# Optimization experiments

Hardware: AMD Instinct MI355X
Metric: run time of the kernel (lower is better)

The kernel has to match this reference:

```python
"""One layer of a hybrid autoregressive decoder trunk with parallel head groups (Hymba-style).

Input  x: (BATCH, SEQ, D_MODEL) float32.  Output: (BATCH, SEQ, D_MODEL).
Layer:  h = RMSNorm(x); ONE combined input projection whose columns are split between
  mixer A: gated DeltaNet (causal short conv on q/k/v, L2-normed q/k, per-head decay and beta,
           chunked delta rule, gated per-head RMSNorm output)
  mixer B: LongNet-style dilated sliding-window attention, (window, dilation) in
           (128,1),(512,4),(2048,16); keys gathered by stride, branch outputs merged with
           weights given by their softmax denominators; NoPE.
  concat(A, B) -> ONE output projection -> residual add;
  RMSNorm -> gated MLP with causal depthwise conv (width 3) between up-projection and SiLU gate
  -> residual add.  Final RMSNorm.
"""
import math
import jax, jax.numpy as jnp
from jax import lax

D_MODEL = 1024
BATCH = 8
SEQ = 2048
DEPTH = 1

GDN_HEADS = 4
GDN_HEAD_DIM = 128
GDN_WIDTH = GDN_HEADS * GDN_HEAD_DIM
GDN_CONV = 4
GDN_CHUNK = 64
DIL_HEADS = 8
DIL_HEAD_DIM = 64
DIL_WIDTH = DIL_HEADS * DIL_HEAD_DIM
DIL_PATTERNS = ((128, 1), (512, 4), (2048, 16))
BAND_BLOCK = 128
MIX_WIDTH = GDN_WIDTH + DIL_WIDTH
IN_COLS = 3 * GDN_WIDTH + GDN_WIDTH + 2 * GDN_HEADS + 3 * DIL_WIDTH
D_FF = 2816
FFN_CONV = 3
EPS = 1e-6


def rmsnorm(x, w):
    xf = x.astype(jnp.float32)
    y = xf * lax.rsqrt(jnp.mean(xf * xf, axis=-1, keepdims=True) + EPS)
    return (y * w.astype(jnp.float32)).astype(x.dtype)


def l2norm(x):
    return x * lax.rsqrt(jnp.sum(x * x, axis=-1, keepdims=True) + EPS)


def causal_dwconv(x, w):
    K = w.shape[0]
    S = x.shape[1]
    xp = jnp.pad(x, ((0, 0), (K - 1, 0), (0, 0)))
    out = xp[:, 0:S, :] * w[0]
    for i in range(1, K):
        out = out + xp[:, i:i + S, :] * w[i]
    return out


def gated_delta_rule(q, k, v, g, beta):
    """Chunked gated delta rule.  q,k: (B,S,H,Dk), v: (B,S,H,Dv), g (log decay), beta: (B,S,H).
    S_t = a_t (I - b_t k_t k_t^T) S_{t-1} + b_t k_t v_t^T ; o_t = S_t^T q_t  (S: Dk x Dv)."""
    B, S, H, Dk = q.shape
    Dv = v.shape[-1]
    C = GDN_CHUNK
    nc = S // C

    def chunk_vec(t):
        return t.reshape(B, nc, C, H, t.shape[-1]).transpose(1, 0, 3, 2, 4)

    def chunk_sc(t):
        return t.reshape(B, nc, C, H).transpose(1, 0, 3, 2)

    qc, kc, vc = chunk_vec(q), chunk_vec(k), chunk_vec(v)
    bc = chunk_sc(beta)
    gc = jnp.cumsum(chunk_sc(g), axis=-1)
    idx = jnp.arange(C)
    incl = idx[:, None] >= idx[None, :]
    strict = idx[:, None] > idx[None, :]
    diff = gc[..., :, None] - gc[..., None, :]
    dec_incl = jnp.where(incl, jnp.exp(jnp.where(incl, diff, 0.0)), 0.0)
    dec_strict = jnp.where(strict, dec_incl, 0.0)
    kk = jnp.einsum('nbhtd,nbhjd->nbhtj', kc, kc)
    lmat = dec_strict * kk * bc[..., None, :]
    gam = jnp.exp(gc)[..., None]
    rhs = jnp.concatenate([vc, gam * kc], axis=-1)
    sol = lax.linalg.triangular_solve(lmat, rhs, left_side=True, lower=True, unit_diagonal=True)
    u_v, w_k = sol[..., :Dv], sol[..., Dv:]
    attn = dec_incl * jnp.einsum('nbhtd,nbhjd->nbhtj', qc, kc) * bc[..., None, :]
    q_dec = gam * qc
    k_end = kc * (jnp.exp(gc[..., -1:] - gc) * bc)[..., None]
    g_end = jnp.exp(gc[..., -1])

    def step(state, xs):
        uv, wk, qd, at, ke, ge = xs
        u = uv - jnp.einsum('bhck,bhkv->bhcv', wk, state)
        o = jnp.einsum('bhck,bhkv->bhcv', qd, state) + jnp.einsum('bhcj,bhjv->bhcv', at, u)
        state = ge[..., None, None] * state + jnp.einsum('bhck,bhcv->bhkv', ke, u)
        return state, o

    s0 = jnp.zeros((B, H, Dk, Dv), jnp.float32)
    _, o = lax.scan(step, s0, (u_v, w_k, q_dec, attn, k_end, g_end))
    return o.transpose(1, 0, 3, 2, 4).reshape(B, S, H, Dv)


def band_attention(q, k, v, n_back):
    """Causal banded attention over a (strided) subsequence: query l sees keys l-n_back..l.
    q,k,v: (..., L, Dh) float32 (q pre-scaled).  Returns unnormalised num, denominator, max."""
    L, Dh = q.shape[-2], q.shape[-1]
    nb = -(-L // BAND_BLOCK)
    pad = nb * BAND_BLOCK - L
    padcfg = [(0, 0)] * (q.ndim - 2) + [(0, pad), (0, 0)]
    lead = q.shape[:-2]

    def blocks(t):
        return jnp.pad(t, padcfg).reshape(*lead, nb, BAND_BLOCK, Dh)

    qb, kb, vb = blocks(q), blocks(k), blocks(v)

    def with_prev(t):
        prev = jnp.concatenate([jnp.zeros_like(t[..., :1, :, :]), t[..., :-1, :, :]], axis=-3)
        return jnp.concatenate([prev, t], axis=-2)

    kk, vv = with_prev(kb), with_prev(vb)
    s = jnp.einsum('...nqd,...nkd->...nqk', qb, kk)
    blk = jnp.arange(nb)[:, None, None] * BAND_BLOCK
    qpos = blk + jnp.arange(BAND_BLOCK)[None, :, None]
    kpos = blk - BAND_BLOCK + jnp.arange(2 * BAND_BLOCK)[None, None, :]
    dist = qpos - kpos
    valid = (dist >= 0) & (dist <= n_back) & (kpos >= 0)
    s = jnp.where(valid, s, -jnp.inf)
    m = jnp.max(s, axis=-1)
    p = jnp.exp(s - m[..., None])
    den = jnp.sum(p, axis=-1)
    num = jnp.einsum('...nqk,...nkd->...nqd', p, vv)
    num = num.reshape(*lead, nb * BAND_BLOCK, Dh)[..., :L, :]
    den = den.reshape(*lead, nb * BAND_BLOCK)[..., :L]
    m = m.reshape(*lead, nb * BAND_BLOCK)[..., :L]
    return num, den, m


def dilated_attention(q, k, v):
    """q,k,v: (B,S,H,Dh).  Each (window, dilation) branch attends to t, t-d, ..., t-window;
    branches merged by their softmax denominators.  Returns (B,S,H*Dh) float32."""
    B, S, H, Dh = q.shape
    qf = q.astype(jnp.float32).transpose(0, 2, 1, 3) * (Dh ** -0.5)
    kf = k.astype(jnp.float32).transpose(0, 2, 1, 3)
    vf = v.astype(jnp.float32).transpose(0, 2, 1, 3)
    nums, dens, ms = [], [], []
    for window, dil in DIL_PATTERNS:
        L = S // dil

        def stride(t):
            return t.reshape(B, H, L, dil, Dh).transpose(0, 1, 3, 2, 4)

        num, den, m = band_attention(stride(qf), stride(kf), stride(vf), window // dil)
        nums.append(num.transpose(0, 1, 3, 2, 4).reshape(B, H, S, Dh))
        dens.append(den.transpose(0, 1, 3, 2).reshape(B, H, S))
        ms.append(m.transpose(0, 1, 3, 2).reshape(B, H, S))
    m_all = jnp.maximum(jnp.maximum(ms[0], ms[1]), ms[2])
    wts = [jnp.exp(mi - m_all) for mi in ms]
    num_tot = wts[0][..., None] * nums[0] + wts[1][..., None] * nums[1] + wts[2][..., None] * nums[2]
    den_tot = wts[0] * dens[0] + wts[1] * dens[1] + wts[2] * dens[2]
    out = num_tot / den_tot[..., None]
    return out.transpose(0, 2, 1, 3).reshape(B, S, H * Dh)


def hybrid_layer(x, norm1_w, w_in, conv_qkv_w, a_log, dt_bias, gdn_norm_w, w_out,
                 norm2_w, w_up, ffn_conv_w, w_down):
    B, S, _ = x.shape
    h = rmsnorm(x, norm1_w)
    proj = h @ w_in
    o1 = 3 * GDN_WIDTH
    o2 = o1 + GDN_WIDTH
    o3 = o2 + GDN_HEADS
    o4 = o3 + GDN_HEADS
    qkv_a, z_a, b_a, a_a, qkv_b = (proj[..., :o1], proj[..., o1:o2], proj[..., o2:o3],
                                   proj[..., o3:o4], proj[..., o4:])
    qkv_a = jax.nn.silu(causal_dwconv(qkv_a, conv_qkv_w)).astype(jnp.float32)
    qa = qkv_a[..., :GDN_WIDTH].reshape(B, S, GDN_HEADS, GDN_HEAD_DIM)
    ka = qkv_a[..., GDN_WIDTH:2 * GDN_WIDTH].reshape(B, S, GDN_HEADS, GDN_HEAD_DIM)
    va = qkv_a[..., 2 * GDN_WIDTH:].reshape(B, S, GDN_HEADS, GDN_HEAD_DIM)
    qa = l2norm(qa) * (GDN_HEAD_DIM ** -0.5)
    ka = l2norm(ka)
    beta = jax.nn.sigmoid(b_a.astype(jnp.float32))
    g = -jnp.exp(a_log.astype(jnp.float32)) * jax.nn.softplus(
        a_a.astype(jnp.float32) + dt_bias.astype(jnp.float32))
    o_a = gated_delta_rule(qa, ka, va, g, beta)
    z = z_a.astype(jnp.float32).reshape(B, S, GDN_HEADS, GDN_HEAD_DIM)
    o_a = (rmsnorm(o_a, gdn_norm_w) * jax.nn.silu(z)).reshape(B, S, GDN_WIDTH).astype(x.dtype)
    qb = qkv_b[..., :DIL_WIDTH].reshape(B, S, DIL_HEADS, DIL_HEAD_DIM)
    kb = qkv_b[..., DIL_WIDTH:2 * DIL_WIDTH].reshape(B, S, DIL_HEADS, DIL_HEAD_DIM)
    vb = qkv_b[..., 2 * DIL_WIDTH:].reshape(B, S, DIL_HEADS, DIL_HEAD_DIM)
    o_b = dilated_attention(qb, kb, vb).astype(x.dtype)
    x = x + jnp.concatenate([o_a, o_b], axis=-1) @ w_out
    h = rmsnorm(x, norm2_w)
    u = causal_dwconv(h @ w_up, ffn_conv_w)
    gate, up = u[..., :D_FF], u[..., D_FF:]
    x = x + (jax.nn.silu(gate) * up) @ w_down
    return x


def setup_inputs(seed: int = 0) -> dict:
    key = jax.random.key(seed)
    ks = jax.random.split(key, 14)
    f32 = jnp.float32
    x = jax.random.normal(ks[0], (BATCH, SEQ, D_MODEL), f32)
    norm1_w = 1.0 + 0.02 * jax.random.normal(ks[1], (DEPTH, D_MODEL), f32)
    w_in = jax.random.normal(ks[2], (DEPTH, D_MODEL, IN_COLS), f32) * D_MODEL ** -0.5
    conv_qkv_w = jax.random.normal(ks[3], (DEPTH, GDN_CONV, 3 * GDN_WIDTH), f32) * GDN_CONV ** -0.5
    a_log = jnp.log(jax.random.uniform(ks[4], (DEPTH, GDN_HEADS), f32, 1.0, 16.0))
    dt = jnp.exp(jax.random.uniform(ks[5], (DEPTH, GDN_HEADS), f32, math.log(1e-3), math.log(1e-1)))
    dt_bias = dt + jnp.log(-jnp.expm1(-dt))
    gdn_norm_w = 1.0 + 0.02 * jax.random.normal(ks[6], (DEPTH, GDN_HEAD_DIM), f32)
    w_out = jax.random.normal(ks[7], (DEPTH, MIX_WIDTH, D_MODEL), f32) * MIX_WIDTH ** -0.5
    norm2_w = 1.0 + 0.02 * jax.random.normal(ks[8], (DEPTH, D_MODEL), f32)
    w_up = jax.random.normal(ks[9], (DEPTH, D_MODEL, 2 * D_FF), f32) * D_MODEL ** -0.5
    ffn_conv_w = jax.random.normal(ks[10], (DEPTH, FFN_CONV, 2 * D_FF), f32) * FFN_CONV ** -0.5
    w_down = jax.random.normal(ks[11], (DEPTH, D_FF, D_MODEL), f32) * D_FF ** -0.5
    final_norm_w = 1.0 + 0.02 * jax.random.normal(ks[12], (D_MODEL,), f32)
    return {"x": x, "norm1_w": norm1_w, "w_in": w_in, "conv_qkv_w": conv_qkv_w,
            "a_log": a_log, "dt_bias": dt_bias, "gdn_norm_w": gdn_norm_w, "w_out": w_out,
            "norm2_w": norm2_w, "w_up": w_up, "ffn_conv_w": ffn_conv_w, "w_down": w_down,
            "final_norm_w": final_norm_w}


def reference(x, norm1_w, w_in, conv_qkv_w, a_log, dt_bias, gdn_norm_w, w_out,
              norm2_w, w_up, ffn_conv_w, w_down, final_norm_w):
    for l in range(DEPTH):
        x = hybrid_layer(x, norm1_w[l], w_in[l], conv_qkv_w[l], a_log[l], dt_bias[l],
                         gdn_norm_w[l], w_out[l], norm2_w[l], w_up[l], ffn_conv_w[l], w_down[l])
    return rmsnorm(x, final_norm_w)
```

## Files before the change

kernel.hip:

```cpp
#include <hip/hip_runtime.h>
#include <hip/hip_cooperative_groups.h>
#include <cstdio>
#include <cstdint>
namespace cg = cooperative_groups;
namespace pg8 {
#define PG8_LAS __attribute__((address_space(3)))
typedef unsigned short bf16_t;
typedef short bf16x8 __attribute__((ext_vector_type(8)));
typedef float f32x4 __attribute__((ext_vector_type(4)));
typedef unsigned u32x4 __attribute__((ext_vector_type(4)));
constexpr int BM = 256, BK = 64, HALF = 128, HTB = HALF * BK * 2  , STAGE_BYTES = 8 * HTB, NXCD = 8, WGM = 8;

__host__ __device__ __forceinline__ int lds_byte(int r, int c) { const int st = (r >> 4) * 2 + (c >> 5), rr = r & 15, cc = c & 31, ob = rr * 64 + cc * 2; return st * 1024 + (ob ^ (((ob >> 9) & 1) << 5)); }
__host__ __device__ __forceinline__ void stage_rc(int b, int& R, int& C) { const int st = b / 1024, sb = b % 1024, swz = sb ^ (((sb >> 9) & 1) << 5); R = (st >> 1) * 16 + swz / 64; C = (st & 1) * 32 + (swz % 64) / 2; }
__host__ __device__ __forceinline__ int perm32(int rho) { const int n = rho >> 4, i = rho & 15; return 8 * (i >> 2) + 4 * n + (i & 3); }

struct Unit { int pm, pn; };
struct Gemm { const bf16_t* A; const bf16_t* Bt; int M, N, K; };

struct StaticOrder {
    int nM, nN, nwg, G, c;
    __host__ __device__ __forceinline__ void init(int M, int N, int G_, int c_) { nM = M / BM; nN = N / BM; nwg = nM * nN; G = G_; c = c_; }
    __host__ __device__ __forceinline__ bool next(int i, Unit& u) const {
        const long L = (long)i * G + c; if (L >= nwg) return false;
        int wgid = (int)L; { const int q = nwg / NXCD, r = nwg % NXCD, xcd = wgid % NXCD, off = wgid / NXCD; wgid = (xcd < r ? xcd * (q + 1) : r * (q + 1) + (xcd - r) * q) + off; }
        const int nig = WGM * nN, gid = wgid / nig, fm = gid * WGM, gsz = (nM - fm) < WGM ? (nM - fm) : WGM;
        u.pm = fm + ((wgid % nig) % gsz); u.pn = (wgid % nig) / gsz; return true;
    }
    __device__ __forceinline__ void a_ready(const Unit&) const {}
    __device__ __forceinline__ void done(const Unit&) const {}
};

__device__ __forceinline__ unsigned cvt_pk_bf16(float lo, float hi) { unsigned r; asm volatile("v_cvt_pk_bf16_f32 %0, %1, %2" : "=v"(r) : "v"(lo), "v"(hi)); return r; }
constexpr float RMS_EPS = 1e-6f;
struct EpiBf16S {
    static constexpr bool PERM = true, AFTER_DRAIN = false;
    bf16_t* O; int ldc; const float* ssq;
    __device__ __forceinline__ void operator()(const f32x4 (&acc)[2][2][4][2], const Unit& u, int wr, int wc, int fr, int fq) const {
        const int row0 = u.pm * BM + wr * 64 + fr; const int col0 = u.pn * BM + wc * 32 + 8 * fq;
#pragma unroll
        for (int ai = 0; ai < 2; ++ai)
#pragma unroll
            for (int m = 0; m < 4; ++m) { const int row = row0 + ai * HALF + m * 16; bf16_t* rowp = O + (size_t)row * ldc + col0;
                const float sc = ssq ? rsqrtf(ssq[row] * (1.0f / 1024.0f) + RMS_EPS) : 1.0f;
#pragma unroll
                for (int bj = 0; bj < 2; ++bj) { const f32x4 v0 = acc[ai][bj][m][0] * sc, v1 = acc[ai][bj][m][1] * sc;
                    u32x4 w; w.x = cvt_pk_bf16(v0[0], v0[1]); w.y = cvt_pk_bf16(v0[2], v0[3]); w.z = cvt_pk_bf16(v1[0], v1[1]); w.w = cvt_pk_bf16(v1[2], v1[3]);
                    *(u32x4*)(rowp + bj * HALF) = w; } }
    }
};
struct EpiResid {
    static constexpr bool PERM = false, AFTER_DRAIN = false;
    const float* base; float* out; bf16_t* xb; float* ssq; int ldc;
    __device__ __forceinline__ void operator()(const f32x4 (&acc)[2][2][4][2], const Unit& u, int wr, int wc, int fr, int fq) const {
        typedef unsigned u32x2v __attribute__((ext_vector_type(2)));
        const int col0 = u.pn * BM + wc * 32 + 4 * fq;
#pragma unroll
        for (int ai = 0; ai < 2; ++ai) {
            f32x4 bv[4][2][2];
#pragma unroll
            for (int m = 0; m < 4; ++m) { const size_t off = (size_t)(u.pm * BM + ai * HALF + wr * 64 + m * 16 + fr) * ldc + col0;
#pragma unroll
                for (int bj = 0; bj < 2; ++bj)
#pragma unroll
                    for (int n = 0; n < 2; ++n) bv[m][bj][n] = *(const f32x4*)(base + off + bj * HALF + n * 16); }
#pragma unroll
            for (int m = 0; m < 4; ++m) { const int row = u.pm * BM + ai * HALF + wr * 64 + m * 16 + fr; const size_t off = (size_t)row * ldc + col0; float s = 0.f;
#pragma unroll
                for (int bj = 0; bj < 2; ++bj)
#pragma unroll
                    for (int n = 0; n < 2; ++n) { const f32x4 v = acc[ai][bj][m][n] + bv[m][bj][n];
                        if (out) *(f32x4*)(out + off + bj * HALF + n * 16) = v; s += (v[0] * v[0] + v[1] * v[1]) + (v[2] * v[2] + v[3] * v[3]);
                        if (xb) { u32x2v w; w.x = cvt_pk_bf16(v[0], v[1]); w.y = cvt_pk_bf16(v[2], v[3]); *(u32x2v*)(xb + off + bj * HALF + n * 16) = w; } }
                if (ssq) { s += __shfl_xor(s, 16); s += __shfl_xor(s, 32); if (fq == 0) atomicAdd(ssq + row, s); } }
            asm volatile("" ::: "memory");
        }
    }
};

__device__ __forceinline__ float dpp_ror1(float v) { return __builtin_bit_cast(float, __builtin_amdgcn_update_dpp(0, __builtin_bit_cast(int, v), 0x121, 0xf, 0xf, false)); }
__device__ __forceinline__ float dpp_ror2(float v) { return __builtin_bit_cast(float, __builtin_amdgcn_update_dpp(0, __builtin_bit_cast(int, v), 0x122, 0xf, 0xf, false)); }
struct EpiConvGate {
    static constexpr bool PERM = true, AFTER_DRAIN = false;
    static constexpr size_t CG_SSQ = (1u << 20) + 768 * 1024, CG_ACT = (size_t)148 << 20, CG_YH = (size_t)236 << 20, CG_UPART = (size_t)240 << 20;
    unsigned char* ws; const float* fw; PG8_LAS unsigned char* ldsb;
    __device__ __forceinline__ void operator()(f32x4 (&acc)[2][2][4][2], const Unit& u, int wr, int wc, int fr0, int fq0) const {
        int fr = fr0, fq = fq0; asm volatile("" : "+v"(fr), "+v"(fq));
        bf16_t* ACT = (bf16_t*)(ws + CG_ACT); const float* ssq = (const float*)(ws + CG_SSQ); float* YH = (float*)(ws + CG_YH); float* UPART = (float*)(ws + CG_UPART);
        PG8_LAS float* halo = (PG8_LAS float*)(ldsb + STAGE_BYTES);
        int cl = wc * 32 + 8 * fq;
        int ch = u.pn * 128 + cl;
        if (fr >= 14) {
#pragma unroll
            for (int ai = 0; ai < 2; ++ai) { const float sc = rsqrtf(ssq[u.pm * BM + ai * HALF + wr * 64 + 48 + fr] * (1.0f / 1024.0f) + RMS_EPS);
#pragma unroll
                for (int bj = 0; bj < 2; ++bj)
#pragma unroll
                    for (int n = 0; n < 2; ++n) { const f32x4 v = acc[ai][bj][3][n] * sc; *(PG8_LAS f32x4*)(halo + (((wr * 2 + ai) * 2 + (fr - 14)) * 256 + bj * 128 + cl + 4 * n)) = v;
                        if (ai == 1 && wr == 1) *(f32x4*)(YH + ((size_t)(u.pm * 22 + u.pn) * 2 + (fr - 14)) * 256 + bj * 128 + cl + 4 * n) = v; } }
        }
        asm volatile("s_waitcnt lgkmcnt(0)" ::: "memory"); __builtin_amdgcn_s_barrier(); asm volatile("" ::: "memory");
        typedef unsigned u32x2v __attribute__((ext_vector_type(2)));
#pragma unroll 1
        for (int n = 0; n < 2; ++n) {
            asm volatile("" : "+v"(fr), "+v"(fq));
            cl = wc * 32 + 8 * fq; ch = u.pn * 128 + cl;
            f32x4 w[3][2];
#pragma unroll
            for (int i = 0; i < 3; ++i)
#pragma unroll
                for (int bj = 0; bj < 2; ++bj) w[i][bj] = *(const f32x4*)(fw + (size_t)i * 5632 + bj * 2816 + ch + 4 * n);
#pragma unroll
            for (int ai = 0; ai < 2; ++ai) {
                const bool top = (ai == 0 && wr == 0);
                const int pblk = (ai == 0) ? 0 : (wr == 0 ? 2 : 1);
                f32x4 q1[2], q2[2];
#pragma unroll
                for (int bj = 0; bj < 2; ++bj) { const f32x4 pv = top ? (f32x4){0.f, 0.f, 0.f, 0.f} : *(const PG8_LAS f32x4*)(halo + ((pblk * 2 + (fr & 1)) * 256 + bj * 128 + cl + 4 * n));
#pragma unroll
                    for (int k = 0; k < 4; ++k) { q1[bj][k] = dpp_ror1(pv[k]); q2[bj][k] = dpp_ror2(pv[k]); } }
#pragma unroll
                for (int m = 0; m < 4; ++m) {
                    const int row = u.pm * BM + ai * HALF + wr * 64 + m * 16 + fr; const float sc = rsqrtf(ssq[row] * (1.0f / 1024.0f) + RMS_EPS);
                    f32x4 cu[2];
#pragma unroll
                    for (int bj = 0; bj < 2; ++bj) { const f32x4 ya = (n == 0) ? acc[ai][bj][m][0] : acc[ai][bj][m][1];
#pragma unroll
                        for (int k = 0; k < 4; ++k) { const float y = ya[k] * sc;
                            const float a1 = dpp_ror1(y), a2 = dpp_ror2(y);
                            const float p1 = (fr == 0) ? q1[bj][k] : a1, p2 = (fr < 2) ? q2[bj][k] : a2;
                            cu[bj][k] = w[2][bj][k] * y + w[1][bj][k] * p1 + w[0][bj][k] * p2; q1[bj][k] = a1; q2[bj][k] = a2; } }
                    if (top && m == 0 && fr < 2 && (u.pm & 7) != 0) {
#pragma unroll
                        for (int bj = 0; bj < 2; ++bj) *(f32x4*)(UPART + ((size_t)(u.pm * 22 + u.pn) * 2 + fr) * 256 + bj * 128 + cl + 4 * n) = cu[bj];
                    }
                    u32x2v o;
#define PG8_SG(k_) (cu[0][k_] * __builtin_amdgcn_rcpf(1.0f + __expf(-cu[0][k_])) * cu[1][k_])
                    o.x = cvt_pk_bf16(PG8_SG(0), PG8_SG(1)); o.y = cvt_pk_bf16(PG8_SG(2), PG8_SG(3));
#undef PG8_SG
                    *(u32x2v*)(ACT + (size_t)row * 2816 + ch + 4 * n) = o;
                    asm volatile("" ::: "memory");
                }
            }
        }
        asm volatile("s_waitcnt lgkmcnt(0)" ::: "memory"); __builtin_amdgcn_s_barrier(); asm volatile("" ::: "memory");
    }
};

struct EpiResidNorm {
    static constexpr bool PERM = false, AFTER_DRAIN = false;
    const bf16_t* base; float* out; float* ssq2; unsigned* cnt; const float* fnw; int ldc;
    __device__ __forceinline__ void operator()(f32x4 (&acc)[2][2][4][2], const Unit& u, int wr, int wc, int fr, int fq) const {
        typedef unsigned u32x2v __attribute__((ext_vector_type(2)));
        const int col0 = u.pn * BM + wc * 32 + 4 * fq;
#pragma unroll
        for (int ai = 0; ai < 2; ++ai) {
            u32x2v bv[4][2][2];
#pragma unroll
            for (int m = 0; m < 4; ++m) { const size_t off = (size_t)(u.pm * BM + ai * HALF + wr * 64 + m * 16 + fr) * ldc + col0;
#pragma unroll
                for (int bj = 0; bj < 2; ++bj)
#pragma unroll
                    for (int n = 0; n < 2; ++n) bv[m][bj][n] = *(const u32x2v*)(base + off + bj * HALF + n * 16); }
#pragma unroll
            for (int m = 0; m < 4; ++m) { const int row = u.pm * BM + ai * HALF + wr * 64 + m * 16 + fr; float s = 0.f;
#pragma unroll
                for (int bj = 0; bj < 2; ++bj)
#pragma unroll
                    for (int n = 0; n < 2; ++n) { const u32x2v bw = bv[m][bj][n]; const f32x4 v = acc[ai][bj][m][n] + (f32x4){__uint_as_float(bw.x << 16), __uint_as_float(bw.x & 0xffff0000u), __uint_as_float(bw.y << 16), __uint_as_float(bw.y & 0xffff0000u)}; acc[ai][bj][m][n] = v; s += (v[0] * v[0] + v[1] * v[1]) + (v[2] * v[2] + v[3] * v[3]); }
                s += __shfl_xor(s, 16); s += __shfl_xor(s, 32);
                if (fq == 0) (void)__hip_atomic_fetch_add(ssq2 + row, s, __ATOMIC_RELAXED, __HIP_MEMORY_SCOPE_AGENT); }
            asm volatile("" ::: "memory");
        }
        asm volatile("s_waitcnt vmcnt(0)" ::: "memory"); __builtin_amdgcn_s_barrier(); asm volatile("" ::: "memory");
        if (wr == 0 && wc == 0 && fr == 0 && fq == 0) {
            __builtin_amdgcn_fence(__ATOMIC_RELEASE, "agent"); asm volatile("s_waitcnt vmcnt(0)" ::: "memory");
            (void)__hip_atomic_fetch_add(cnt + 16 * u.pm, 1u, __ATOMIC_RELAXED, __HIP_MEMORY_SCOPE_AGENT);
            unsigned sp = 0;
            while (__hip_atomic_load(cnt + 16 * u.pm, __ATOMIC_RELAXED, __HIP_MEMORY_SCOPE_AGENT) < 4u) { __builtin_amdgcn_s_sleep(1); if (++sp > (1u << 22)) break; }
            __builtin_amdgcn_fence(__ATOMIC_ACQUIRE, "agent"); asm volatile("s_waitcnt vmcnt(0)" ::: "memory");
        }
        __builtin_amdgcn_s_barrier(); asm volatile("" ::: "memory");
        f32x4 nw[2][2];
#pragma unroll
        for (int bj = 0; bj < 2; ++bj)
#pragma unroll
            for (int n = 0; n < 2; ++n) nw[bj][n] = *(const f32x4*)(fnw + col0 + bj * HALF + n * 16);
#pragma unroll
        for (int ai = 0; ai < 2; ++ai)
#pragma unroll
            for (int m = 0; m < 4; ++m) { const int row = u.pm * BM + ai * HALF + wr * 64 + m * 16 + fr; const size_t off = (size_t)row * ldc + col0;
                const float rstd = rsqrtf(__hip_atomic_load(ssq2 + row, __ATOMIC_RELAXED, __HIP_MEMORY_SCOPE_AGENT) * (1.0f / 1024.0f) + RMS_EPS);
#pragma unroll
                for (int bj = 0; bj < 2; ++bj)
#pragma unroll
                    for (int n = 0; n < 2; ++n) { const f32x4 v = acc[ai][bj][m][n]; *(f32x4*)(out + off + bj * HALF + n * 16) = (f32x4){v[0] * rstd * nw[bj][n][0], v[1] * rstd * nw[bj][n][1], v[2] * rstd * nw[bj][n][2], v[3] * rstd * nw[bj][n][3]}; } }
    }
};
template <class Epi, class Sched, bool ALIGN_EPI = false, bool SP2 = false>
__device__ __forceinline__ void gemm_phase(PG8_LAS unsigned char* lds, const Gemm g, const Sched& S, const Epi& E) {
    const int tid = threadIdx.x, wid = __builtin_amdgcn_readfirstlane(tid >> 6), lane = tid & 63, wr = wid >> 2, wc = wid & 3, fr = lane & 15, fq = lane >> 4;
    const int K = g.K, nt = K / BK;
    unsigned voffA[2], voffB[2];
#pragma unroll
    for (int i = 0; i < 2; ++i) { int R, C; stage_rc(tid * 16 + i * 8192, R, C); const int Rb = Epi::PERM ? ((R & ~31) + perm32(R & 31)) : R;
        voffA[i] = (unsigned)(R * K + C) * 2u; voffB[i] = (unsigned)(Rb * K + C) * 2u; }
    const size_t kstep = (size_t)(BK * 2);
    const size_t hstep = (size_t)HALF * K * 2;
    const size_t tstep = 2 * hstep;
    const unsigned ldsw = (unsigned)wid * 1024u;
    const int aoff = lds_byte(wr * 64 + fr, fq * 8), boff = lds_byte(wc * 32 + fr, fq * 8);
#define PG8_SA(b, h) (((b) * 2 + (h)) * HTB)
#define PG8_SB(b, h) ((4 + (b) * 2 + (h)) * HTB)
#define PG8_STAGE(bufoff, gbase, voff) do { _Pragma("unroll") for (int _i = 0; _i < 2; ++_i) \
        __builtin_amdgcn_global_load_lds((const unsigned*)((const char*)(gbase) + (voff)[_i]), (PG8_LAS unsigned*)(lds + (bufoff) + ldsw + _i * 8192), 16, 0, 0); } while (0)
#define PG8_LDA(dst, b, h) do { _Pragma("unroll") for (int m = 0; m < 4; ++m) _Pragma("unroll") for (int k = 0; k < 2; ++k) dst[m][k] = *(const PG8_LAS bf16x8*)(lds + PG8_SA(b, h) + aoff + m * 2048 + k * 1024); } while (0)
#define PG8_LDB(dst, b, h) do { _Pragma("unroll") for (int n = 0; n < 2; ++n) _Pragma("unroll") for (int k = 0; k < 2; ++k) dst[n][k] = *(const PG8_LAS bf16x8*)(lds + PG8_SB(b, h) + boff + n * 2048 + k * 1024); } while (0)
#define PG8_MMA(ai, bj, At, Bt) do { __builtin_amdgcn_s_setprio(1); _Pragma("unroll") for (int m = 0; m < 4; ++m) _Pragma("unroll") for (int n = 0; n < 2; ++n) _Pragma("unroll") for (int k = 0; k < 2; ++k) \
        acc[ai][bj][m][n] = __builtin_amdgcn_mfma_f32_16x16x32_bf16(Bt[n][k], At[m][k], acc[ai][bj][m][n], 0, 0, 0); __builtin_amdgcn_s_setprio(0); } while (0)
#define PG8_WAIT_V(n) asm volatile("s_waitcnt vmcnt(" #n ")" ::: "memory")
#define PG8_WAIT_L(n) asm volatile("s_waitcnt lgkmcnt(" #n ")" ::: "memory")
#define PG8_BAR __builtin_amdgcn_s_barrier()
#define PG8_SCHED __builtin_amdgcn_sched_barrier(0)
    Unit cur, nxt; int ui = 0;
    if (!S.next(0, cur)) return;
// ... 405 lines not shown
#pragma unroll
                for (int kk = 0; kk < 4; ++kk) xi = __builtin_amdgcn_mfma_f32_16x16x4f32(Ti[(I * 16 + fr) * 20 + 4 * fq + kk], acc[kk], xi, 0, 0, 0);
                X[I] = xi;
                if (isv) { v2u w; w.x = pk2(xi[0], xi[1]); w.y = pk2(xi[2], xi[3]); *(v2u*)(UVF + (size_t)task * 16384 + (size_t)((C * 4 + I) * 64 + lane) * 8) = w; }
                else {
#pragma unroll
                    for (int e2 = 0; e2 < 4; ++e2) WKs[(16 * I + 4 * fq + e2) * 136 + col] = (bf16)(pk2(xi[e2], 0.f) & 0xffffu); }
            }
        }
        __syncthreads();
        for (int q = tid; q < 1024; q += NTHR) { const int blk = q >> 6, l2 = q & 63, i = l2 & 15, f = l2 >> 4, mb = blk >> 2, ks = blk & 3, t = 16 * mb + i;
            const v2u p0 = *(const LAS v2u*)(WKs + t * 136 + 32 * ks + 4 * f), p1 = *(const LAS v2u*)(WKs + t * 136 + 32 * ks + 16 + 4 * f);
            *(v4u*)(gops + q * 16) = (v4u){p0.x, p0.y, p1.x, p1.y}; }
        __syncthreads();
    }
}

__device__ __forceinline__ bf16x8 pack8(const f32x4 a, const f32x4 b) {
    v4u w; w.x = pk2(a[0], a[1]); w.y = pk2(a[2], a[3]); w.z = pk2(b[0], b[1]); w.w = pk2(b[2], b[3]); return __builtin_bit_cast(bf16x8, w);
}
__device__ __forceinline__ void gdn_scan(const Args& A, LAS unsigned char* lds, int bh, int tid, int lane, int wave) {
    const int b = bh >> 2, h = bh & 3, fr = lane & 15, fq = lane >> 4, vs = wave;
    const unsigned char* gops = (const unsigned char*)A.out + (size_t)bh * 32 * GOPS_CHUNK;
    const unsigned char* uvf = A.ws + WS_XN + (size_t)bh * 32 * 16384; const float* GE = (const float*)(A.ws + WS_GE) + bh * 32;
    float* Op = (float*)(A.ws + WS_OA) + ((size_t)b * SEQ + 4 * fq) * GW + h * 128 + 16 * vs + fr;
    f32x4 S[8];
#pragma unroll
    for (int i = 0; i < 8; ++i) S[i] = (f32x4){0.f, 0.f, 0.f, 0.f};
    const float gev = GE[lane & 31];
#define SCAN_DMA(chunk, bufoff) do { _Pragma("unroll") for (int i_ = 0; i_ < 9; ++i_) { const int p_ = wave + 8 * i_; \
        const unsigned char* s_ = (p_ < 56) ? (gops + (size_t)(chunk) * GOPS_CHUNK + p_ * 1024) : (uvf + (size_t)(chunk) * 16384 + (p_ - 56) * 1024); \
        __builtin_amdgcn_global_load_lds((const unsigned*)(s_ + lane * 16), (LAS unsigned*)(lds + (bufoff) + p_ * 1024), 16, 0, 0); } } while (0)
    SCAN_DMA(0, 0); SCAN_DMA(1, SCAN_BUF);
    asm volatile("s_waitcnt vmcnt(0)" ::: "memory"); __syncthreads();
#pragma unroll 1
    for (int n = 0; n < 32; ++n) {
        const LAS unsigned char* cur = lds + (n & 1) * SCAN_BUF;
        const float ge = __builtin_bit_cast(float, __builtin_amdgcn_readlane(__builtin_bit_cast(int, gev), n));
        bf16x8 Sb[4];
#pragma unroll
        for (int ks = 0; ks < 4; ++ks) Sb[ks] = pack8(S[2 * ks], S[2 * ks + 1]);
        f32x4 u[4];
#pragma unroll
        for (int mb = 0; mb < 4; ++mb) { f32x4 p = (f32x4){0.f, 0.f, 0.f, 0.f};
#pragma unroll
            for (int ks = 0; ks < 4; ++ks) p = __builtin_amdgcn_mfma_f32_16x16x32_bf16(*(const LAS bf16x8*)(cur + ((mb * 4 + ks) * 64 + lane) * 16), Sb[ks], p, 0, 0, 0);
            const v2u uw = *(const LAS v2u*)(cur + GOPS_CHUNK + ((vs * 4 + mb) * 64 + lane) * 8);
            u[mb] = (f32x4){bflo(uw.x) - p[0], bfhi(uw.x) - p[1], bflo(uw.y) - p[2], bfhi(uw.y) - p[3]}; }
        bf16x8 ub[2]; ub[0] = pack8(u[0], u[1]); ub[1] = pack8(u[2], u[3]);
        f32x4 o[4];
#pragma unroll
        for (int mb = 0; mb < 4; ++mb) { f32x4 acc = (f32x4){0.f, 0.f, 0.f, 0.f};
#pragma unroll
            for (int ks = 0; ks < 4; ++ks) acc = __builtin_amdgcn_mfma_f32_16x16x32_bf16(*(const LAS bf16x8*)(cur + 16384 + ((mb * 4 + ks) * 64 + lane) * 16), Sb[ks], acc, 0, 0, 0);
#pragma unroll
            for (int ks2 = 0; ks2 < 2; ++ks2) if (ks2 <= (mb >> 1)) acc = __builtin_amdgcn_mfma_f32_16x16x32_bf16(*(const LAS bf16x8*)(cur + 32768 + ((mb * 2 + ks2) * 64 + lane) * 16), ub[ks2], acc, 0, 0, 0);
            o[mb] = acc; }
#pragma unroll
        for (int dkb = 0; dkb < 8; ++dkb) { f32x4 acc = S[dkb] * ge;
#pragma unroll
            for (int ks2 = 0; ks2 < 2; ++ks2) acc = __builtin_amdgcn_mfma_f32_16x16x32_bf16(*(const LAS bf16x8*)(cur + 40960 + ((dkb * 2 + ks2) * 64 + lane) * 16), ub[ks2], acc, 0, 0, 0);
            S[dkb] = acc; }
        asm volatile("s_waitcnt vmcnt(0)" ::: "memory"); __syncthreads();
        if (n + 2 < 32) SCAN_DMA(n + 2, (n & 1) * SCAN_BUF);
        float* orow = Op + (size_t)(64 * n) * GW;
#pragma unroll
        for (int mb = 0; mb < 4; ++mb) { float* q = orow + (size_t)(16 * mb) * GW; q[0] = o[mb][0]; q[GW] = o[mb][1]; q[2 * GW] = o[mb][2]; q[3 * GW] = o[mb][3]; }
    }
    asm volatile("s_waitcnt vmcnt(0)" ::: "memory"); __syncthreads();
#undef SCAN_DMA
}


__device__ __forceinline__ void attn_fast(const Args& A, LAS unsigned char* lds, int lane, int wave) {
    const bf16* PROJ = (const bf16*)(A.ws + WS_PROJ); bf16* CAT = (bf16*)(A.ws + WS_CAT);
    unsigned* ctr = (unsigned*)(A.ws + WS_CTL);
    LAS bf16* Vt = (LAS bf16*)(lds + wave * 8192);
    const int fr = lane & 15, fq = lane >> 4;
    const int kk = lane & 31, vslot = 8 * ((kk & 15) >> 2) + 4 * (kk >> 4) + (kk & 3), vch = lane >> 5;
    constexpr float SC = 0.125f * 1.4426950408889634f;
    const int myx = (int)(__builtin_amdgcn_s_getreg((3 << 11) | 20) & 0x7u);
    int qi = 0;
    for (;;) {
        int wt = 512, xq = 0;
        while (qi < 8) { xq = (myx + qi) & 7; unsigned wt_ = 0; if (lane == 0) wt_ = atomicAdd(ctr + 16 * xq, 1u); wt = __builtin_amdgcn_readfirstlane(wt_); if (wt < 512) break; ++qi; }
        if (qi >= 8) break;
        const int b = wt >> 6, h = xq, rem = wt & 63, T = 7 - (rem >> 3), c4 = rem & 7, cA = (c4 & 3) + 8 * (c4 >> 2), cB = cA + 4, t0 = 256 * T;
        const bf16* Pb = PROJ + (size_t)b * SEQ * NP;
        const int tqA = t0 + cA + 16 * fr, tqB = tqA + 4;
        bf16x8 qfA[2], qfB[2];
#pragma unroll
        for (int ks = 0; ks < 2; ++ks) { qfA[ks] = *(const bf16x8*)(Pb + (size_t)tqA * NP + PC_QB + h * 64 + 32 * ks + 8 * fq); qfB[ks] = *(const bf16x8*)(Pb + (size_t)tqB * NP + PC_QB + h * 64 + 32 * ks + 8 * fq); }
        const int n2 = ((t0 + 240) >> 4) + 1, g2 = (n2 + 31) >> 5;
        const int lo1 = max(t0 + cA - 512, cA & 3), n1 = ((t0 + cB + 240 - lo1) >> 2) + 1, g1 = (n1 + 31) >> 5;
        const int lo0 = max(t0 + cA - 128, 0), n0 = (t0 + cB + 240 - lo0) + 1, g0 = (n0 + 31) >> 5;
        const int NG = 2 * g2 + g1 + g0;
        f32x4 OA[4], OB[4];
#pragma unroll
        for (int i = 0; i < 4; ++i) { OA[i] = (f32x4){0.f, 0.f, 0.f, 0.f}; OB[i] = OA[i]; }
        float mA = -INFINITY, lA = 0.f, mB = -INFINITY, lB = 0.f;
        v4u kc[4], vc[4], kn[4], vn[4];
#define ATT_DEC(f, kst, str, mode) do { if ((f) < g2) { str = 16; kst = cA + 512 * (f); mode = 1; } else if ((f) < 2 * g2) { str = 16; kst = cB + 512 * ((f) - g2); mode = 2; } \
            else if ((f) < 2 * g2 + g1) { str = 4; kst = lo1 + 128 * ((f) - 2 * g2); mode = 3; } else { str = 1; kst = lo0 + 32 * ((f) - 2 * g2 - g1); mode = 3; } } while (0)
#define ATT_LOAD(kreg, vreg, kst, str) do { \
            _Pragma("unroll") for (int j = 0; j < 2; ++j) { const int tk = min((kst) + (str) * (16 * j + fr), SEQ - 1); \
                _Pragma("unroll") for (int ks = 0; ks < 2; ++ks) kreg[2 * j + ks] = *(const v4u*)(Pb + (size_t)tk * NP + PC_KB + h * 64 + 32 * ks + 8 * fq); } \
            { const int tk = min((kst) + (str) * kk, SEQ - 1); \
                _Pragma("unroll") for (int i = 0; i < 4; ++i) vreg[i] = *(const v4u*)(Pb + (size_t)tk * NP + PC_VB + h * 64 + 8 * (vch + 2 * i)); } } while (0)
#define ATT_CLS(O_, m_, l_, qf_, tq_) do { \
            f32x4 d0 = (f32x4){0.f, 0.f, 0.f, 0.f}, d1 = d0; \
            _Pragma("unroll") for (int ks = 0; ks < 2; ++ks) { d0 = __builtin_amdgcn_mfma_f32_16x16x32_bf16(__builtin_bit_cast(bf16x8, kc[ks]), qf_[ks], d0, 0, 0, 0); \
                                                             d1 = __builtin_amdgcn_mfma_f32_16x16x32_bf16(__builtin_bit_cast(bf16x8, kc[2 + ks]), qf_[ks], d1, 0, 0, 0); } \
            float s[8]; float mloc = -INFINITY; \
            const int dv = (((tq_) - kst) >> shl) - 4 * fq;        \
            _Pragma("unroll") for (int e2 = 0; e2 < 8; ++e2) { const float x = (e2 < 4 ? d0[e2 & 3] : d1[e2 & 3]) * SC; \
                s[e2] = ((unsigned)(dv - (16 * (e2 >> 2) + (e2 & 3))) <= 128u) ? x : -INFINITY; mloc = fmaxf(mloc, s[e2]); } \
            mloc = fmaxf(mloc, __shfl_xor(mloc, 16)); mloc = fmaxf(mloc, __shfl_xor(mloc, 32)); \
            const float mnew = fmaxf(m_, mloc), alpha = __builtin_amdgcn_exp2f(m_ - mnew); m_ = mnew; \
            float psum = 0.f; \
            _Pragma("unroll") for (int e2 = 0; e2 < 8; ++e2) { s[e2] = __builtin_amdgcn_exp2f(s[e2] - mnew); psum += s[e2]; } \
            l_ = l_ * alpha + psum; \
            const bf16x8 pb = pack8((f32x4){s[0], s[1], s[2], s[3]}, (f32x4){s[4], s[5], s[6], s[7]}); \
            _Pragma("unroll") for (int db = 0; db < 4; ++db) O_[db] = __builtin_amdgcn_mfma_f32_16x16x32_bf16(va[db], pb, O_[db] * alpha, 0, 0, 0); } while (0)
        int kst, str, mode; ATT_DEC(0, kst, str, mode); ATT_LOAD(kc, vc, kst, str);
#pragma unroll 1
        for (int f = 0; f < NG; ++f) {
            int kstn = 0, strn = 1, moden = 0;
            if (f + 1 < NG) { ATT_DEC(f + 1, kstn, strn, moden); ATT_LOAD(kn, vn, kstn, strn); }
#pragma unroll
            for (int i = 0; i < 4; ++i) { const int dd = 8 * (vch + 2 * i); const v4u w = vc[i];
                Vt[(dd + 0) * 40 + vslot] = (bf16)(w.x & 0xffffu); Vt[(dd + 1) * 40 + vslot] = (bf16)(w.x >> 16); Vt[(dd + 2) * 40 + vslot] = (bf16)(w.y & 0xffffu); Vt[(dd + 3) * 40 + vslot] = (bf16)(w.y >> 16);
                Vt[(dd + 4) * 40 + vslot] = (bf16)(w.z & 0xffffu); Vt[(dd + 5) * 40 + vslot] = (bf16)(w.z >> 16); Vt[(dd + 6) * 40 + vslot] = (bf16)(w.w & 0xffffu); Vt[(dd + 7) * 40 + vslot] = (bf16)(w.w >> 16); }
            bf16x8 va[4];
#pragma unroll
            for (int db = 0; db < 4; ++db) va[db] = *(const LAS bf16x8*)(Vt + (16 * db + fr) * 40 + 8 * fq);
            const int shl = (str == 16) ? 4 : (str == 4 ? 2 : 0);
            if (mode & 1) ATT_CLS(OA, mA, lA, qfA, tqA);
            if (mode & 2) ATT_CLS(OB, mB, lB, qfB, tqB);
#pragma unroll
            for (int i = 0; i < 4; ++i) { kc[i] = kn[i]; vc[i] = vn[i]; }
            kst = kstn; str = strn; mode = moden;
        }
#undef ATT_DEC
#undef ATT_LOAD
#undef ATT_CLS
        lA += __shfl_xor(lA, 16); lA += __shfl_xor(lA, 32); lB += __shfl_xor(lB, 16); lB += __shfl_xor(lB, 32);
        const float invA = 1.0f / lA, invB = 1.0f / lB;
        bf16* op = CAT + ((size_t)b * SEQ + tqA) * DM + GW + h * 64 + 4 * fq;
#pragma unroll
        for (int db = 0; db < 4; ++db) { v2u w; w.x = pk2(OA[db][0] * invA, OA[db][1] * invA); w.y = pk2(OA[db][2] * invA, OA[db][3] * invA); *(v2u*)(op + 16 * db) = w;
            v2u w2; w2.x = pk2(OB[db][0] * invB, OB[db][1] * invB); w2.y = pk2(OB[db][2] * invB, OB[db][3] * invB); *(v2u*)(op + 4 * DM + 16 * db) = w2; }
    }
}

__device__ __forceinline__ void attn_simple(const Args& A, int tid, int lane, int wave) {
    const bf16* PROJ = (const bf16*)(A.ws + WS_PROJ); bf16* CAT = (bf16*)(A.ws + WS_CAT);
    unsigned* ctr = (unsigned*)(A.ws + WS_CTL);
    for (;;) {
        unsigned wt_ = 0; if (lane == 0) wt_ = atomicAdd(ctr, 1u); const int wt = __builtin_amdgcn_readfirstlane(wt_);
        if (wt >= (M / 64) * AH) break;
        const int h = wt % AH, tb = wt / AH, row = tb * 64 + lane, b = row / SEQ, t = row % SEQ;
        float q[64], acc[64];
        { const v4u* qp = (const v4u*)(PROJ + (size_t)row * NP + PC_QB + h * 64);
#pragma unroll
          for (int j = 0; j < 8; ++j) { const v4u w = qp[j]; q[8 * j + 0] = bflo(w.x) * 0.125f; q[8 * j + 1] = bfhi(w.x) * 0.125f; q[8 * j + 2] = bflo(w.y) * 0.125f; q[8 * j + 3] = bfhi(w.y) * 0.125f;
              q[8 * j + 4] = bflo(w.z) * 0.125f; q[8 * j + 5] = bfhi(w.z) * 0.125f; q[8 * j + 6] = bflo(w.w) * 0.125f; q[8 * j + 7] = bfhi(w.w) * 0.125f; } }
#pragma unroll
        for (int j = 0; j < 64; ++j) acc[j] = 0.f;
        float mx = -1e30f, l = 0.f;
        for (int br = 0; br < 3; ++br) {
            const int stride = br == 0 ? 1 : (br == 1 ? 4 : 16);
            for (int i = 0; i <= 128; ++i) {
                const int tk = t - i * stride; if (tk < 0) break;
                const size_t krow = (size_t)(b * SEQ + tk) * NP;
                const v4u* kp = (const v4u*)(PROJ + krow + PC_KB + h * 64); const v4u* vp = (const v4u*)(PROJ + krow + PC_VB + h * 64);
                float s = 0.f;
#pragma unroll
                for (int j = 0; j < 8; ++j) { const v4u w = kp[j]; s += q[8 * j + 0] * bflo(w.x) + q[8 * j + 1] * bfhi(w.x) + q[8 * j + 2] * bflo(w.y) + q[8 * j + 3] * bfhi(w.y)
                                                                       + q[8 * j + 4] * bflo(w.z) + q[8 * j + 5] * bfhi(w.z) + q[8 * j + 6] * bflo(w.w) + q[8 * j + 7] * bfhi(w.w); }
                const float mn = fmaxf(mx, s), sc = __expf(mx - mn), p = __expf(s - mn); mx = mn; l = l * sc + p;
#pragma unroll
                for (int j = 0; j < 8; ++j) { const v4u w = vp[j];
                    acc[8 * j + 0] = acc[8 * j + 0] * sc + p * bflo(w.x); acc[8 * j + 1] = acc[8 * j + 1] * sc + p * bfhi(w.x); acc[8 * j + 2] = acc[8 * j + 2] * sc + p * bflo(w.y); acc[8 * j + 3] = acc[8 * j + 3] * sc + p * bfhi(w.y);
                    acc[8 * j + 4] = acc[8 * j + 4] * sc + p * bflo(w.z); acc[8 * j + 5] = acc[8 * j + 5] * sc + p * bfhi(w.z); acc[8 * j + 6] = acc[8 * j + 6] * sc + p * bflo(w.w); acc[8 * j + 7] = acc[8 * j + 7] * sc + p * bfhi(w.w); }
            }
        }
        const float inv = 1.0f / l; v4u* op = (v4u*)(CAT + (size_t)row * DM + GW + h * 64);
#pragma unroll
        for (int j = 0; j < 8; ++j) { v4u w; w.x = pk2(acc[8 * j] * inv, acc[8 * j + 1] * inv); w.y = pk2(acc[8 * j + 2] * inv, acc[8 * j + 3] * inv); w.z = pk2(acc[8 * j + 4] * inv, acc[8 * j + 5] * inv); w.w = pk2(acc[8 * j + 6] * inv, acc[8 * j + 7] * inv); op[j] = w; }
    }
}
__device__ __forceinline__ void gated_norm(const Args& A, int lane, int wave) {
    const bf16* PROJ = (const bf16*)(A.ws + WS_PROJ); bf16* CAT = (bf16*)(A.ws + WS_CAT); const float* OA = (const float*)(A.ws + WS_OA); const float* gw = A.in[6];
    const float w0 = gw[2 * lane], w1 = gw[2 * lane + 1];
    const int gwv = blockIdx.x * NWAVES + wave, NGW = gridDim.x * NWAVES;
    for (int wt0 = gwv; wt0 < M * GH; wt0 += 8 * NGW) {
        float2 o[8]; unsigned zz[8];
#pragma unroll
        for (int i = 0; i < 8; ++i) { const int wt = min(wt0 + i * NGW, M * GH - 1), row = wt / GH, h = wt % GH;
            o[i] = *(const float2*)(OA + (size_t)row * GW + h * 128 + 2 * lane); zz[i] = *(const unsigned*)(PROJ + (size_t)row * NP + PC_Z + h * 128 + 2 * lane); }
#pragma unroll
        for (int i = 0; i < 8; ++i) { const int wt = wt0 + i * NGW; if (wt >= M * GH) break; const int row = wt / GH, h = wt % GH;
            const float ms = wave_sum(o[i].x * o[i].x + o[i].y * o[i].y) * (1.0f / 128.0f), r = rsqrtf(ms + RMS_EPS);
            *(unsigned*)(CAT + (size_t)row * DM + h * 128 + 2 * lane) = pk2(o[i].x * r * w0 * silu_f(bflo(zz[i])), o[i].y * r * w1 * silu_f(bfhi(zz[i]))); }
    }
}

__device__ __forceinline__ void gated_norm_bh(const Args& A, int bh, int lane, int wave) {
    const int b = bh >> 2, h = bh & 3;
    const bf16* Zp = (const bf16*)(A.ws + WS_PROJ) + (size_t)b * SEQ * NP + PC_Z + h * 128 + 2 * lane; bf16* Cp = (bf16*)(A.ws + WS_CAT) + (size_t)b * SEQ * DM + h * 128 + 2 * lane;
    const float* Op = (const float*)(A.ws + WS_OA) + (size_t)b * SEQ * GW + h * 128 + 2 * lane; const float* gw = A.in[6];
    const float w0 = gw[2 * lane], w1 = gw[2 * lane + 1];
    __builtin_amdgcn_fence(__ATOMIC_ACQUIRE, "agent");
#pragma unroll 1
    for (int r0 = wave * 16; r0 < SEQ; r0 += NWAVES * 16) {
        float2 o[16]; unsigned zz[16];
#pragma unroll
        for (int i = 0; i < 16; ++i) { o[i] = *(const float2*)(Op + (size_t)(r0 + i) * GW); zz[i] = *(const unsigned*)(Zp + (size_t)(r0 + i) * NP); }
#pragma unroll
        for (int i = 0; i < 16; ++i) { const float ms = wave_sum(o[i].x * o[i].x + o[i].y * o[i].y) * (1.0f / 128.0f), r = rsqrtf(ms + RMS_EPS);
            *(unsigned*)(Cp + (size_t)(r0 + i) * DM) = pk2(o[i].x * r * w0 * silu_f(bflo(zz[i])), o[i].y * r * w1 * silu_f(bfhi(zz[i]))); }
    }
}
__device__ __forceinline__ void ffn_conv_half(const Args& A, int half, int tid) {
    const bf16* Y = (const bf16*)(A.ws + WS_Y); bf16* ACT = (bf16*)(A.ws + WS_ACT); const float* fw = A.in[10];
    constexpr int HC = DFF / 2;
    for (size_t it = (size_t)blockIdx.x * NTHR + tid; it < (size_t)M * (HC / 8); it += (size_t)gridDim.x * NTHR) {
        const int row = (int)(it / (HC / 8)), g8 = (int)(it % (HC / 8)), cl = g8 * 8, pn = cl >> 7, j = cl & 127, t = row % SEQ, ch = half * HC + cl;
        float ga[8], ua[8];
#pragma unroll
        for (int e = 0; e < 8; ++e) { ga[e] = 0.f; ua[e] = 0.f; }
#pragma unroll
        for (int i = 0; i < 3; ++i) { const int ts = t - 2 + i; if (ts < 0) continue;
            const bf16* yr = Y + (size_t)(row - 2 + i) * DFF + 256 * pn + j; const v4u g = *(const v4u*)yr, u = *(const v4u*)(yr + 128);
// ... 184 lines not shown
```

Measured before the change: 766.4 us.

## Process four query residue classes per attention work item and use mov_dpp in conv epilogue

The dilated-attention work item now covers four query residue classes (stride-4 offsets) instead of two, so the dense and stride-4 key blocks are loaded and staged once and shared by four online-softmax accumulators. This halves the number of work items and cuts repeated K/V gathers for the short-window branches, at the cost of more registers per wave and less parallelism. The conv-gate epilogue also switches the DPP lane rotates to mov_dpp with bound_ctrl, and moves the second accumulator half into the first slot so it can be indexed with a constant, which avoids a runtime select.

```diff
diff --git a/kernel.hip b/kernel.hip
--- a/kernel.hip
+++ b/kernel.hip
@@ -78,8 +78,8 @@
     }
 };
 
-__device__ __forceinline__ float dpp_ror1(float v) { return __builtin_bit_cast(float, __builtin_amdgcn_update_dpp(0, __builtin_bit_cast(int, v), 0x121, 0xf, 0xf, false)); }
-__device__ __forceinline__ float dpp_ror2(float v) { return __builtin_bit_cast(float, __builtin_amdgcn_update_dpp(0, __builtin_bit_cast(int, v), 0x122, 0xf, 0xf, false)); }
+__device__ __forceinline__ float dpp_ror1(float v) { return __builtin_bit_cast(float, __builtin_amdgcn_mov_dpp(__builtin_bit_cast(int, v), 0x121, 0xf, 0xf, true)); }
+__device__ __forceinline__ float dpp_ror2(float v) { return __builtin_bit_cast(float, __builtin_amdgcn_mov_dpp(__builtin_bit_cast(int, v), 0x122, 0xf, 0xf, true)); }
 struct EpiConvGate {
     static constexpr bool PERM = true, AFTER_DRAIN = false;
     static constexpr size_t CG_SSQ = (1u << 20) + 768 * 1024, CG_ACT = (size_t)148 << 20, CG_YH = (size_t)236 << 20, CG_UPART = (size_t)240 << 20;
@@ -124,7 +124,7 @@
                     const int row = u.pm * BM + ai * HALF + wr * 64 + m * 16 + fr; const float sc = rsqrtf(ssq[row] * (1.0f / 1024.0f) + RMS_EPS);
                     f32x4 cu[2];
 #pragma unroll
-                    for (int bj = 0; bj < 2; ++bj) { const f32x4 ya = (n == 0) ? acc[ai][bj][m][0] : acc[ai][bj][m][1];
+                    for (int bj = 0; bj < 2; ++bj) { const f32x4 ya = acc[ai][bj][m][0];
 #pragma unroll
                         for (int k = 0; k < 4; ++k) { const float y = ya[k] * sc;
                             const float a1 = dpp_ror1(y), a2 = dpp_ror2(y);
@@ -141,6 +141,14 @@
                     *(u32x2v*)(ACT + (size_t)row * 2816 + ch + 4 * n) = o;
                     asm volatile("" ::: "memory");
                 }
+            }
+            if (n == 0) {
+#pragma unroll
+                for (int ai = 0; ai < 2; ++ai)
+#pragma unroll
+                    for (int bj = 0; bj < 2; ++bj)
+#pragma unroll
+                        for (int m = 0; m < 4; ++m) acc[ai][bj][m][0] = acc[ai][bj][m][1];
             }
         }
         asm volatile("s_waitcnt lgkmcnt(0)" ::: "memory"); __builtin_amdgcn_s_barrier(); asm volatile("" ::: "memory");
@@ -712,26 +720,27 @@
     const int myx = (int)(__builtin_amdgcn_s_getreg((3 << 11) | 20) & 0x7u);
     int qi = 0;
     for (;;) {
-        int wt = 512, xq = 0;
-        while (qi < 8) { xq = (myx + qi) & 7; unsigned wt_ = 0; if (lane == 0) wt_ = atomicAdd(ctr + 16 * xq, 1u); wt = __builtin_amdgcn_readfirstlane(wt_); if (wt < 512) break; ++qi; }
+        int wt = 256, xq = 0;
+        while (qi < 8) { xq = (myx + qi) & 7; unsigned wt_ = 0; if (lane == 0) wt_ = atomicAdd(ctr + 16 * xq, 1u); wt = __builtin_amdgcn_readfirstlane(wt_); if (wt < 256) break; ++qi; }
         if (qi >= 8) break;
-        const int b = wt >> 6, h = xq, rem = wt & 63, T = 7 - (rem >> 3), c4 = rem & 7, cA = (c4 & 3) + 8 * (c4 >> 2), cB = cA + 4, t0 = 256 * T;
+        const int b = wt >> 5, h = xq, rem = wt & 31, T = 7 - (rem >> 2), c0 = rem & 3, t0 = 256 * T;
         const bf16* Pb = PROJ + (size_t)b * SEQ * NP;
-        const int tqA = t0 + cA + 16 * fr, tqB = tqA + 4;
-        bf16x8 qfA[2], qfB[2];
-#pragma unroll
-        for (int ks = 0; ks < 2; ++ks) { qfA[ks] = *(const bf16x8*)(Pb + (size_t)tqA * NP + PC_QB + h * 64 + 32 * ks + 8 * fq); qfB[ks] = *(const bf16x8*)(Pb + (size_t)tqB * NP + PC_QB + h * 64 + 32 * ks + 8 * fq); }
+        const int tq0 = t0 + c0 + 16 * fr;
+        bf16x8 qf0[2], qf1[2], qf2[2], qf3[2];
+#pragma unroll
+        for (int ks = 0; ks < 2; ++ks) { const bf16* qp = Pb + (size_t)tq0 * NP + PC_QB + h * 64 + 32 * ks + 8 * fq;
+            qf0[ks] = *(const bf16x8*)qp; qf1[ks] = *(const bf16x8*)(qp + 4 * NP); qf2[ks] = *(const bf16x8*)(qp + 8 * NP); qf3[ks] = *(const bf16x8*)(qp + 12 * NP); }
         const int n2 = ((t0 + 240) >> 4) + 1, g2 = (n2 + 31) >> 5;
-        const int lo1 = max(t0 + cA - 512, cA & 3), n1 = ((t0 + cB + 240 - lo1) >> 2) + 1, g1 = (n1 + 31) >> 5;
-        const int lo0 = max(t0 + cA - 128, 0), n0 = (t0 + cB + 240 - lo0) + 1, g0 = (n0 + 31) >> 5;
-        const int NG = 2 * g2 + g1 + g0;
-        f32x4 OA[4], OB[4];
-#pragma unroll
-        for (int i = 0; i < 4; ++i) { OA[i] = (f32x4){0.f, 0.f, 0.f, 0.f}; OB[i] = OA[i]; }
-        float mA = -INFINITY, lA = 0.f, mB = -INFINITY, lB = 0.f;
+        const int lo1 = max(t0 + c0 - 512, c0), n1 = ((t0 + c0 + 12 + 240 - lo1) >> 2) + 1, g1 = (n1 + 31) >> 5;
+        const int lo0 = max(t0 + c0 - 128, 0), n0 = (t0 + c0 + 12 + 240 - lo0) + 1, g0 = (n0 + 31) >> 5;
+        const int NG = 4 * g2 + g1 + g0;
+        f32x4 O0[4], O1[4], O2[4], O3[4];
+#pragma unroll
+        for (int i = 0; i < 4; ++i) { O0[i] = (f32x4){0.f, 0.f, 0.f, 0.f}; O1[i] = O0[i]; O2[i] = O0[i]; O3[i] = O0[i]; }
+        float m0 = -INFINITY, l0 = 0.f, m1 = -INFINITY, l1 = 0.f, m2 = -INFINITY, l2 = 0.f, m3 = -INFINITY, l3 = 0.f;
         v4u kc[4], vc[4], kn[4], vn[4];
-#define ATT_DEC(f, kst, str, mode) do { if ((f) < g2) { str = 16; kst = cA + 512 * (f); mode = 1; } else if ((f) < 2 * g2) { str = 16; kst = cB + 512 * ((f) - g2); mode = 2; } \
-            else if ((f) < 2 * g2 + g1) { str = 4; kst = lo1 + 128 * ((f) - 2 * g2); mode = 3; } else { str = 1; kst = lo0 + 32 * ((f) - 2 * g2 - g1); mode = 3; } } while (0)
+#define ATT_DEC(f, kst, str, mode) do { if ((f) < 4 * g2) { const int ci_ = (f) / g2; str = 16; kst = c0 + 4 * ci_ + 512 * ((f) - ci_ * g2); mode = 1 << ci_; } \
+            else if ((f) < 4 * g2 + g1) { str = 4; kst = lo1 + 128 * ((f) - 4 * g2); mode = 15; } else { str = 1; kst = lo0 + 32 * ((f) - 4 * g2 - g1); mode = 15; } } while (0)
 #define ATT_LOAD(kreg, vreg, kst, str) do { \
             _Pragma("unroll") for (int j = 0; j < 2; ++j) { const int tk = min((kst) + (str) * (16 * j + fr), SEQ - 1); \
                 _Pragma("unroll") for (int ks = 0; ks < 2; ++ks) kreg[2 * j + ks] = *(const v4u*)(Pb + (size_t)tk * NP + PC_KB + h * 64 + 32 * ks + 8 * fq); } \
@@ -765,8 +774,10 @@
 #pragma unroll
             for (int db = 0; db < 4; ++db) va[db] = *(const LAS bf16x8*)(Vt + (16 * db + fr) * 40 + 8 * fq);
             const int shl = (str == 16) ? 4 : (str == 4 ? 2 : 0);
-            if (mode & 1) ATT_CLS(OA, mA, lA, qfA, tqA);
-            if (mode & 2) ATT_CLS(OB, mB, lB, qfB, tqB);
+            if (mode & 1) ATT_CLS(O0, m0, l0, qf0, tq0);
+            if (mode & 2) ATT_CLS(O1, m1, l1, qf1, tq0 + 4);
+            if (mode & 4) ATT_CLS(O2, m2, l2, qf2, tq0 + 8);
+            if (mode & 8) ATT_CLS(O3, m3, l3, qf3, tq0 + 12);
 #pragma unroll
             for (int i = 0; i < 4; ++i) { kc[i] = kn[i]; vc[i] = vn[i]; }
             kst = kstn; str = strn; mode = moden;
@@ -774,12 +785,11 @@
 #undef ATT_DEC
 #undef ATT_LOAD
 #undef ATT_CLS
-        lA += __shfl_xor(lA, 16); lA += __shfl_xor(lA, 32); lB += __shfl_xor(lB, 16); lB += __shfl_xor(lB, 32);
-        const float invA = 1.0f / lA, invB = 1.0f / lB;
-        bf16* op = CAT + ((size_t)b * SEQ + tqA) * DM + GW + h * 64 + 4 * fq;
-#pragma unroll
-        for (int db = 0; db < 4; ++db) { v2u w; w.x = pk2(OA[db][0] * invA, OA[db][1] * invA); w.y = pk2(OA[db][2] * invA, OA[db][3] * invA); *(v2u*)(op + 16 * db) = w;
-            v2u w2; w2.x = pk2(OB[db][0] * invB, OB[db][1] * invB); w2.y = pk2(OB[db][2] * invB, OB[db][3] * invB); *(v2u*)(op + 4 * DM + 16 * db) = w2; }
+        bf16* op = CAT + ((size_t)b * SEQ + tq0) * DM + GW + h * 64 + 4 * fq;
+#define ATT_OUT(O_, l_, ci_) do { float lt = l_; lt += __shfl_xor(lt, 16); lt += __shfl_xor(lt, 32); const float inv = 1.0f / lt; \
+            _Pragma("unroll") for (int db = 0; db < 4; ++db) { v2u w; w.x = pk2(O_[db][0] * inv, O_[db][1] * inv); w.y = pk2(O_[db][2] * inv, O_[db][3] * inv); *(v2u*)(op + (ci_) * 4 * DM + 16 * db) = w; } } while (0)
+        ATT_OUT(O0, l0, 0); ATT_OUT(O1, l1, 1); ATT_OUT(O2, l2, 2); ATT_OUT(O3, l3, 3);
+#undef ATT_OUT
     }
 }
 
```

Result: faster. 746.8 us (-2.6%).
